# Kernel tuning notes

Measured on AMD Instinct MI355X. Metric: run time of the kernel, lower is better.

The kernel has to match this reference:

```python
"""Hybrid YOCO-style decoder trunk: 2 multi-scale causal pooling layers, then 2 multi-head
latent attention (MLA) layers that all read one shared latent K/V, macaron SwiGLU pairs in
every layer, RMSNorm pre-normalisation, final RMSNorm.

Inputs: x (BATCH, SEQ, D_MODEL) float32 plus learned parameters.
Output: (BATCH, SEQ, D_MODEL).
"""
import jax, jax.numpy as jnp
from jax import lax

D_MODEL = 1024
BATCH = 2
SEQ = 16384
DEPTH = 4

N_A_LAYERS = DEPTH // 2
N_B_LAYERS = DEPTH - N_A_LAYERS

POOL_WINDOWS = (2, 4, 8, 16)
N_POOL_GROUPS = len(POOL_WINDOWS)
POOL_GROUP = D_MODEL // N_POOL_GROUPS

N_HEADS = 16
QK_NOPE_DIM = 128
QK_ROPE_DIM = 64
QK_DIM = QK_NOPE_DIM + QK_ROPE_DIM
V_DIM = 128
Q_LORA_RANK = 256
KV_LORA_RANK = 128
ROPE_THETA = 10000.0
Q_BLOCK = 128

D_FF = 2816
RMS_EPS = 1e-6


def rmsnorm(x, g):
    xf = x.astype(jnp.float32)
    y = xf * lax.rsqrt(jnp.mean(xf * xf, axis=-1, keepdims=True) + RMS_EPS)
    return (y * g.astype(jnp.float32)).astype(x.dtype)


def swiglu(u, wg, wu, wd):
    return (jax.nn.silu(u @ wg) * (u @ wu)) @ wd


def rope_tables(seq):
    pos = jnp.arange(seq, dtype=jnp.float32)
    inv_freq = ROPE_THETA ** (-jnp.arange(0, QK_ROPE_DIM, 2, dtype=jnp.float32) / QK_ROPE_DIM)
    ang = pos[:, None] * inv_freq[None, :]
    return jnp.cos(ang), jnp.sin(ang)


def apply_rope(x, cos, sin):
    half = x.shape[-1] // 2
    x1, x2 = x[..., :half], x[..., half:]
    c, s = cos.astype(x.dtype), sin.astype(x.dtype)
    return jnp.concatenate([x1 * c - x2 * s, x1 * s + x2 * c], axis=-1)


def pool_mixer(u, w_groups, scale):
    """u (B,S,D); w_groups (G,Dg,Dg); scale (D,). Causal trailing-window mean minus token."""
    B, S, D = u.shape
    uf = u.astype(jnp.float32)
    c = jnp.cumsum(uf, axis=1)
    count = jnp.arange(1, S + 1, dtype=jnp.float32)[None, :, None]
    outs = []
    for g, w in enumerate(POOL_WINDOWS):
        sl = slice(g * POOL_GROUP, (g + 1) * POOL_GROUP)
        cg = c[..., sl]
        lag = jnp.pad(cg, ((0, 0), (w, 0), (0, 0)))[:, :S]
        mean = (cg - lag) / jnp.minimum(count, float(w))
        outs.append(mean - uf[..., sl])
    y = jnp.stack(outs, axis=2).astype(u.dtype)
    z = jnp.einsum('bsgc,gcd->bsgd', y, w_groups).reshape(B, S, D)
    return z * scale


def mla_shared_kv(h, kv_in_norm, w_dkv, ckv_norm, w_uk, w_uv, cos, sin):
    """Shared latent K/V from the residual stream after the last mixer-A layer."""
    u = rmsnorm(h, kv_in_norm)
    kv_a = u @ w_dkv
    c_kv = rmsnorm(kv_a[..., :KV_LORA_RANK], ckv_norm)
    k_rope = apply_rope(kv_a[..., KV_LORA_RANK:], cos[None], sin[None])
    k_nope = jnp.einsum('bsr,rhd->bshd', c_kv, w_uk)
    v = jnp.einsum('bsr,rhd->bshd', c_kv, w_uv)
    return k_nope, k_rope, v


def mla_attention(u, q_lora_norm, w_dq, w_uq, w_o, k_nope, k_rope, v, cos, sin):
    """Causal MLA with per-layer query side over shared K/V; swept in 128-query blocks."""
    B, S, _ = u.shape
    cq = rmsnorm(u @ w_dq, q_lora_norm)
    q = jnp.einsum('bsr,rhd->bshd', cq, w_uq)
    q_nope = q[..., :QK_NOPE_DIM]
    q_rope = apply_rope(q[..., QK_NOPE_DIM:], cos[None, :, None], sin[None, :, None])
    nblk = S // Q_BLOCK
    qn = q_nope.reshape(B, nblk, Q_BLOCK, N_HEADS, QK_NOPE_DIM).transpose(1, 0, 2, 3, 4)
    qr = q_rope.reshape(B, nblk, Q_BLOCK, N_HEADS, QK_ROPE_DIM).transpose(1, 0, 2, 3, 4)
    scale = QK_DIM ** -0.5
    key_pos = jnp.arange(S)

    def block(args):
        i, qn_b, qr_b = args
        s = (jnp.einsum('bqhd,bkhd->bhqk', qn_b, k_nope)
             + jnp.einsum('bqhr,bkr->bhqk', qr_b, k_rope))
        s = s.astype(jnp.float32) * scale
        q_pos = i * Q_BLOCK + jnp.arange(Q_BLOCK)
        mask = key_pos[None, :] <= q_pos[:, None]
        s = jnp.where(mask[None, None], s, -jnp.inf)
        p = jax.nn.softmax(s, axis=-1).astype(v.dtype)
        return jnp.einsum('bhqk,bkhd->bqhd', p, v)

    o = lax.map(block, (jnp.arange(nblk), qn, qr))
    o = o.transpose(1, 0, 2, 3, 4).reshape(B, S, N_HEADS * V_DIM)
    return o @ w_o


def setup_inputs(seed: int = 0) -> dict:
    key = jax.random.key(seed)
    ks = jax.random.split(key, 32)
    f32 = jnp.float32

    def w(k, shape, fan_in):
        return jax.random.normal(k, shape, f32) * (fan_in ** -0.5)

    def gain(k, shape):
        return 1.0 + 0.02 * jax.random.normal(k, shape, f32)

    D, F, G, Dg = D_MODEL, D_FF, N_POOL_GROUPS, POOL_GROUP
    return {
        "x": jax.random.normal(ks[0], (BATCH, SEQ, D), f32),
        "ffn_pre_norm": gain(ks[1], (DEPTH, D)),
        "ffn_pre_wg": w(ks[2], (DEPTH, D, F), D),
        "ffn_pre_wu": w(ks[3], (DEPTH, D, F), D),
        "ffn_pre_wd": w(ks[4], (DEPTH, F, D), F),
        "mix_norm": gain(ks[5], (DEPTH, D)),
        "ffn_post_norm": gain(ks[6], (DEPTH, D)),
        "ffn_post_wg": w(ks[7], (DEPTH, D, F), D),
        "ffn_post_wu": w(ks[8], (DEPTH, D, F), D),
        "ffn_post_wd": w(ks[9], (DEPTH, F, D), F),
        "pool_w": w(ks[10], (N_A_LAYERS, G, Dg, Dg), Dg),
        "pool_scale": gain(ks[11], (N_A_LAYERS, D)),
        "kv_in_norm": gain(ks[12], (D,)),
        "w_dkv": w(ks[13], (D, KV_LORA_RANK + QK_ROPE_DIM), D),
        "ckv_norm": gain(ks[14], (KV_LORA_RANK,)),
        "w_uk": w(ks[15], (KV_LORA_RANK, N_HEADS, QK_NOPE_DIM), KV_LORA_RANK),
        "w_uv": w(ks[16], (KV_LORA_RANK, N_HEADS, V_DIM), KV_LORA_RANK),
        "q_lora_norm": gain(ks[17], (N_B_LAYERS, Q_LORA_RANK)),
        "w_dq": w(ks[18], (N_B_LAYERS, D, Q_LORA_RANK), D),
        "w_uq": w(ks[19], (N_B_LAYERS, Q_LORA_RANK, N_HEADS, QK_DIM), Q_LORA_RANK),
        "w_o": w(ks[20], (N_B_LAYERS, N_HEADS * V_DIM, D), N_HEADS * V_DIM),
        "final_norm": gain(ks[21], (D,)),
    }


def reference(x, ffn_pre_norm, ffn_pre_wg, ffn_pre_wu, ffn_pre_wd, mix_norm,
              ffn_post_norm, ffn_post_wg, ffn_post_wu, ffn_post_wd,
              pool_w, pool_scale, kv_in_norm, w_dkv, ckv_norm, w_uk, w_uv,
              q_lora_norm, w_dq, w_uq, w_o, final_norm):
    S = x.shape[1]
    cos, sin = rope_tables(S)
    h = x
    k_nope = k_rope = v = None
    for l in range(DEPTH):
        h = h + 0.5 * swiglu(rmsnorm(h, ffn_pre_norm[l]), ffn_pre_wg[l], ffn_pre_wu[l], ffn_pre_wd[l])
        u = rmsnorm(h, mix_norm[l])
        if l < N_A_LAYERS:
            h = h + pool_mixer(u, pool_w[l], pool_scale[l])
        else:
            j = l - N_A_LAYERS
            h = h + mla_attention(u, q_lora_norm[j], w_dq[j], w_uq[j], w_o[j],
                                  k_nope, k_rope, v, cos, sin)
        h = h + 0.5 * swiglu(rmsnorm(h, ffn_post_norm[l]), ffn_post_wg[l], ffn_post_wu[l], ffn_post_wd[l])
        if l == N_A_LAYERS - 1:
            k_nope, k_rope, v = mla_shared_kv(h, kv_in_norm, w_dkv, ckv_norm, w_uk, w_uv, cos, sin)
    return rmsnorm(h, final_norm)
```

## Files before the change

### kernel.hip

```cpp
#include <hip/hip_runtime.h>
#include <hip/hip_cooperative_groups.h>
#include <cstdio>
#include <cstdint>
namespace cg = cooperative_groups;
namespace pg8 {
#define PG8_LAS __attribute__((address_space(3)))
typedef unsigned short bf16_t;
typedef short bf16x8 __attribute__((ext_vector_type(8)));
typedef float f32x4 __attribute__((ext_vector_type(4)));
typedef unsigned u32x4 __attribute__((ext_vector_type(4)));
constexpr int BM = 256, BK = 64, HALF = 128, HTB = HALF * BK * 2  , STAGE_BYTES = 8 * HTB, NXCD = 8, WGM = 8;

__host__ __device__ __forceinline__ int lds_byte(int r, int c) { const int st = (r >> 4) * 2 + (c >> 5), rr = r & 15, cc = c & 31, ob = rr * 64 + cc * 2; return st * 1024 + (ob ^ (((ob >> 9) & 1) << 5)); }
__host__ __device__ __forceinline__ void stage_rc(int b, int& R, int& C) { const int st = b / 1024, sb = b % 1024, swz = sb ^ (((sb >> 9) & 1) << 5); R = (st >> 1) * 16 + swz / 64; C = (st & 1) * 32 + (swz % 64) / 2; }
__host__ __device__ __forceinline__ int perm32(int rho) { const int n = rho >> 4, i = rho & 15; return 8 * (i >> 2) + 4 * n + (i & 3); }

struct Unit { int pm, pn; };
struct Gemm { const bf16_t* A; const bf16_t* Bt; int M, N, K; };

struct StaticOrder {
    int nM, nN, nwg, G, c;
    __host__ __device__ void init(int M, int N, int G_, int c_) { nM = M / BM; nN = N / BM; nwg = nM * nN; G = G_; c = c_; }
    __host__ __device__ bool next(int i, Unit& u) const {
        const long L = (long)i * G + c; if (L >= nwg) return false;
// ... 240 lines not shown
#pragma unroll
        for (int ai = 0; ai < 2; ++ai)
#pragma unroll
            for (int m = 0; m < 4; ++m) {
                const size_t off = (size_t)(row0 + ai * 128 + m * 16) * D + col0;
#pragma unroll
                for (int bj = 0; bj < 2; ++bj) {
                    f32x4 b0, b1;
                    if (base32) { b0 = *(const f32x4*)(base32 + off + bj * 128); b1 = *(const f32x4*)(base32 + off + bj * 128 + 4); }
                    else { const u32x4 w = *(const u32x4*)(base16 + off + bj * 128); b0 = bf_lo4(w.x, w.y); b1 = bf_lo4(w.z, w.w); }
                    const f32x4 v0 = b0 + acc[ai][bj][m][0] * sc[bj][0], v1 = b1 + acc[ai][bj][m][1] * sc[bj][1];
                    u32x4 o; o.x = pk2(v0.x, v0.y); o.y = pk2(v0.z, v0.w); o.z = pk2(v1.x, v1.y); o.w = pk2(v1.z, v1.w);
                    *(u32x4*)(out + off + bj * 128) = o;
                }
                if (m & 1) asm volatile("" ::: "memory");
            }
    }
};
struct EpiF32 {
    static constexpr bool PERM = false, AFTER_DRAIN = false;
    float* O;
    __device__ __forceinline__ void operator()(const f32x4 (&acc)[2][2][4][2], const Unit& u, int wr, int wc, int fr, int fq) const {
        const int row0 = u.pm * 256 + wr * 64 + fr, col0 = wc * 32 + 4 * fq;
#pragma unroll
        for (int ai = 0; ai < 2; ++ai)
#pragma unroll
            for (int m = 0; m < 4; ++m)
#pragma unroll
                for (int bj = 0; bj < 2; ++bj)
#pragma unroll
                    for (int n = 0; n < 2; ++n) *(f32x4*)(O + (size_t)(row0 + ai * 128 + m * 16) * 256 + col0 + bj * 128 + n * 16) = acc[ai][bj][m][n];
    }
};
struct EpiQN {
    static constexpr bool PERM = true, AFTER_DRAIN = false;
    bf16_t* Q;
    __device__ __forceinline__ void operator()(const f32x4 (&acc)[2][2][4][2], const Unit& u, int wr, int wc, int fr, int fq) const {
        const int row0 = u.pm * 256 + wr * 64 + fr;
#pragma unroll
        for (int ai = 0; ai < 2; ++ai)
#pragma unroll
            for (int m = 0; m < 4; ++m)
#pragma unroll
                for (int bj = 0; bj < 2; ++bj) {
                    const f32x4 v0 = acc[ai][bj][m][0] * C2, v1 = acc[ai][bj][m][1] * C2;
                    u32x4 w; w.x = pk2(v0.x, v0.y); w.y = pk2(v0.z, v0.w); w.z = pk2(v1.x, v1.y); w.w = pk2(v1.z, v1.w);
                    *(u32x4*)(Q + (size_t)(row0 + ai * 128 + m * 16) * 3072 + (2 * u.pn + bj) * 192 + wc * 32 + 8 * fq) = w;
                }
    }
};
struct EpiQR {
    static constexpr bool PERM = true, AFTER_DRAIN = false;
    bf16_t* Q; const float* COS; const float* SIN;
    __device__ __forceinline__ void operator()(const f32x4 (&acc)[2][2][4][2], const Unit& u, int wr, int wc, int fr, int fq) const {
        const int row0 = u.pm * 256 + wr * 64 + fr;
        const int head = 4 * u.pn + wc, i0 = 8 * fq;
#pragma unroll
        for (int ai = 0; ai < 2; ++ai)
#pragma unroll
            for (int m = 0; m < 4; ++m) {
                const int row = row0 + ai * 128 + m * 16, pos = row & (S - 1);
                const f32x4 c0 = *(const f32x4*)(COS + pos * 32 + i0), c1 = *(const f32x4*)(COS + pos * 32 + i0 + 4);
                const f32x4 s0 = *(const f32x4*)(SIN + pos * 32 + i0), s1 = *(const f32x4*)(SIN + pos * 32 + i0 + 4);
                const f32x4 x1a = acc[ai][0][m][0], x1b = acc[ai][0][m][1], x2a = acc[ai][1][m][0], x2b = acc[ai][1][m][1];
                const f32x4 o1a = (x1a * c0 - x2a * s0) * C2, o1b = (x1b * c1 - x2b * s1) * C2;
                const f32x4 o2a = (x1a * s0 + x2a * c0) * C2, o2b = (x1b * s1 + x2b * c1) * C2;
                bf16_t* qp = Q + (size_t)row * 3072 + head * 192 + 128 + i0;
                u32x4 w; w.x = pk2(o1a.x, o1a.y); w.y = pk2(o1a.z, o1a.w); w.z = pk2(o1b.x, o1b.y); w.w = pk2(o1b.z, o1b.w);
                *(u32x4*)qp = w;
                w.x = pk2(o2a.x, o2a.y); w.y = pk2(o2a.z, o2a.w); w.z = pk2(o2b.x, o2b.y); w.w = pk2(o2b.z, o2b.w);
                *(u32x4*)(qp + 32) = w;
                asm volatile("" ::: "memory");
            }
    }
};
struct PoolOrder {
    int G, c;
    __device__ __forceinline__ bool next(int i, Unit& u) const { const int L = i * G + c; if (L >= 4 * (T / 256)) return false; u.pm = L; u.pn = L >> 7; return true; }
    __device__ __forceinline__ void a_ready(const Unit&) const {}
    __device__ __forceinline__ void done(const Unit&) const {}
};

__device__ __forceinline__ void transpose_item(const float* __restrict__ W, int ldw, bf16_t* WT, int ldt, LAS float* scr, int k0, int n0, int r0, int lane) {
#pragma unroll 8
    for (int i = 0; i < 32; ++i) { const int kk = 2 * i + (lane >> 5); scr[kk * 33 + (lane & 31)] = W[(size_t)(k0 + kk) * ldw + n0 + (lane & 31)]; }
    asm volatile("s_waitcnt lgkmcnt(0)" ::: "memory");
    const int c = lane & 7;
#pragma unroll
    for (int j = 0; j < 4; ++j) {
        const int n = (lane >> 3) + 8 * j; const LAS float* s = scr + (8 * c) * 33 + n;
        u32x4 o; o.x = pk2(s[0 * 33], s[1 * 33]); o.y = pk2(s[2 * 33], s[3 * 33]); o.z = pk2(s[4 * 33], s[5 * 33]); o.w = pk2(s[6 * 33], s[7 * 33]);
        *(u32x4*)(WT + (size_t)(r0 + n) * ldt + k0 + 8 * c) = o;
    }
    asm volatile("s_waitcnt lgkmcnt(0)" ::: "memory");
}

__device__ __forceinline__ void norm_phase(const float* src, const float* gain, bf16_t* dst, int gw, int NGW, int lane) {
    f32x4 g[4];
#pragma unroll
    for (int j = 0; j < 4; ++j) g[j] = ((const f32x4*)gain)[lane + 64 * j];
    for (int m = gw; m < T; m += NGW) {
        const f32x4* xr = (const f32x4*)(src + (size_t)m * D) + lane;
        f32x4 v[4]; float s = 0.f;
#pragma unroll
        for (int j = 0; j < 4; ++j) { v[j] = xr[64 * j]; s += dot4(v[j], v[j]); }
        const float rstd = 1.0f / sqrtf(wave_sum(s) * (1.0f / D) + RMS_EPS);
        u32x2* o8 = (u32x2*)(dst + (size_t)m * D) + lane;
#pragma unroll
        for (int j = 0; j < 4; ++j) { const f32x4 o = v[j] * rstd * g[j]; u32x2 w; w.x = pk2(o.x, o.y); w.y = pk2(o.z, o.w); o8[64 * j] = w; }
    }
}
__device__ __forceinline__ void norm_phase16(const bf16_t* src, const float* gain, bf16_t* dst, int gw, int NGW, int lane) {
    f32x4 g[4];
    g[0] = *(const f32x4*)(gain + 8 * lane); g[1] = *(const f32x4*)(gain + 8 * lane + 4); g[2] = *(const f32x4*)(gain + 512 + 8 * lane); g[3] = *(const f32x4*)(gain + 512 + 8 * lane + 4);
    for (int m0 = gw; m0 < T; m0 += 4 * NGW) {
        u32x4 wa[4], wb[4];
#pragma unroll
        for (int q = 0; q < 4; ++q) { const int m = m0 + q * NGW; if (m < T) { wa[q] = *(const u32x4*)(src + (size_t)m * D + 8 * lane); wb[q] = *(const u32x4*)(src + (size_t)m * D + 512 + 8 * lane); } }
// ... 85 lines not shown
}
__device__ __forceinline__ void pool_y_phase(const bf16_t* H, const float* gain, bf16_t* Y, LAS float* rs, int bid, int G, int tid, int lane, int wave) {
    for (int chunk = bid; chunk < T / 64; chunk += G) {
        const int t0 = chunk * 64, bstart = (t0 >> 14) << 14;
        for (int rr = wave; rr < 80; rr += NWAVES) {
            const int t = t0 - 16 + rr;
            float rstd = 0.f;
            if (t >= bstart) {
                const u32x4 wa = *(const u32x4*)(H + (size_t)t * D + 8 * lane), wb = *(const u32x4*)(H + (size_t)t * D + 512 + 8 * lane);
                const f32x4 a = bf_lo4(wa.x, wa.y), b = bf_lo4(wa.z, wa.w), c = bf_lo4(wb.x, wb.y), d = bf_lo4(wb.z, wb.w);
                rstd = 1.0f / sqrtf(wave_sum((dot4(a, a) + dot4(b, b)) + (dot4(c, c) + dot4(d, d))) * (1.0f / D) + RMS_EPS);
            }
            if (lane == 0) rs[rr] = rstd;
        }
        __syncthreads();
        {
            const int g = wave >> 1, idx = (wave & 1) * 64 + lane, oct = idx & 31, tq = idx >> 5;
            if (g == 0) pool_rows<2>(H, gain, Y, rs, t0, bstart, 0, oct, tq);
            else if (g == 1) pool_rows<4>(H, gain, Y, rs, t0, bstart, 1, oct, tq);
            else if (g == 2) pool_rows<8>(H, gain, Y, rs, t0, bstart, 2, oct, tq);
            else pool_rows<16>(H, gain, Y, rs, t0, bstart, 3, oct, tq);
        }
        __syncthreads();
    }
}

__device__ __forceinline__ int crow(int r, int hi) { return (r & 3) + 8 * (r >> 2) + 4 * hi; }
__device__ __forceinline__ bf16x8 pack8(const f32x16& x, int s) {
    u32x4 p; p.x = pk2(x[8 * s], x[8 * s + 1]); p.y = pk2(x[8 * s + 2], x[8 * s + 3]); p.z = pk2(x[8 * s + 4], x[8 * s + 5]); p.w = pk2(x[8 * s + 6], x[8 * s + 7]);
    return __builtin_bit_cast(bf16x8, p);
}
__device__ __forceinline__ void glds16(const void* gsrc, unsigned lds_dst) { unsigned keep;
    asm volatile("s_mov_b32 %0, m0\n\ts_mov_b32 m0, %2\n\ts_nop 0\n\tglobal_load_lds_dwordx4 %1, off\n\ts_mov_b32 m0, %0" : "=&s"(keep) : "v"(gsrc), "s"(lds_dst) : "memory"); }
#define SGB_VMASK 0x402
#define SCHEDB() __builtin_amdgcn_sched_barrier(0)
#define SGB_MV(nm, nv) do { _Pragma("unroll") for (int g_ = 0; g_ < (nm); ++g_) { __builtin_amdgcn_sched_group_barrier(0x008, 1, 0); __builtin_amdgcn_sched_group_barrier(SGB_VMASK, (nv), 0); } } while (0)
#define H_LOAD(kb, g, dst) do { _Pragma("unroll") for (int e_ = 0; e_ < 4; ++e_) { const int s_ = 4 * (g) + e_; \
        if (s_ < 8) dst[e_] = *(const LAS bf16x8*)(lds + ka[s_ & 1] + (512 * (s_ >> 1) + 12288 * (kb))); \
        else        dst[e_] = *(const LAS bf16x8*)(lds + kr[s_ - 8] + (8192 + 12288 * (kb))); } } while (0)
#define H_MMA(S, g, src) do { _Pragma("unroll") for (int e_ = 0; e_ < 4; ++e_) S = __builtin_amdgcn_mfma_f32_32x32x16_bf16(src[e_], qf[4 * (g) + e_], S, 0, 0, 0); } while (0)
#define HV_LOAD(h, c, dst) do { _Pragma("unroll") for (int k_ = 0; k_ < 2; ++k_) { \
        dst[2 * k_] = __builtin_amdgcn_ds_read_tr16_b64_v4i16((LAS s16x4*)(lds + va[0] + ((h) * 12288 + k_ * 4096 + 512 * (c)))); \
        dst[2 * k_ + 1] = __builtin_amdgcn_ds_read_tr16_b64_v4i16((LAS s16x4*)(lds + va[1] + ((h) * 12288 + k_ * 4096 + 2048 + 512 * (c)))); } } while (0)
#define HV_MMA(h, c, src) do { _Pragma("unroll") for (int k_ = 0; k_ < 2; ++k_) { \
        const bf16x8 vf_ = __builtin_shufflevector(src[2 * k_], src[2 * k_ + 1], 0, 1, 2, 3, 4, 5, 6, 7); \
        o[c] = __builtin_amdgcn_mfma_f32_32x32x16_bf16(vf_, pf[2 * (h) + k_], o[c], 0, 0, 0); } } while (0)
#define EXP8_PIN(S, lo) do { float e_[8]; _Pragma("unroll") for (int r_ = 0; r_ < 8; ++r_) e_[r_] = __builtin_amdgcn_exp2f(S[(lo) + r_]); \
        asm volatile("" : "+v"(e_[0]), "+v"(e_[1]), "+v"(e_[2]), "+v"(e_[3]), "+v"(e_[4]), "+v"(e_[5]), "+v"(e_[6]), "+v"(e_[7])); \
        _Pragma("unroll") for (int r_ = 0; r_ < 8; ++r_) S[(lo) + r_] = e_[r_]; } while (0)
__device__ __forceinline__ float half_max(const f32x16& x) {
    float m = fmaxf(fmaxf(x[0], x[1]), x[2]);
#pragma unroll
    for (int r = 3; r < 15; r += 2) m = fmaxf(fmaxf(m, x[r]), x[r + 1]);
    m = fmaxf(m, x[15]);
    return fmaxf(m, __shfl_xor(m, 32));
}
__device__ __forceinline__ bf16x8 scale_pf(bf16x8 p, float sc) {
    u32x4 u = __builtin_bit_cast(u32x4, p); u32x4 r;
#pragma unroll
    for (int i = 0; i < 4; ++i) { const float lo = __uint_as_float(u[i] << 16) * sc, hi = __uint_as_float(u[i] & 0xffff0000u) * sc; r[i] = pk2(lo, hi); }
    return __builtin_bit_cast(bf16x8, r);
}
__device__ __forceinline__ void attn_tile2(LAS unsigned char* lds, const bf16x8 (&qf)[12], f32x16& negm, f32x16 (&o)[4], float& mref, float& lsum,
                                           const unsigned (&ka)[2], const unsigned (&kr)[4], const unsigned (&va)[2], bool first, bool last, int qpos, int kb0) {
    f32x16 s0, s1;
    bf16x8 A0[4], A1[4], pf[4];
    s16x4 V0[4], V1[4];
    H_LOAD(0, 0, A0); H_LOAD(0, 1, A1);
    __builtin_amdgcn_s_setprio(1);
// ... 5 lines not shown
    H_LOAD(0, 2, A0); SCHEDB();
    H_MMA(s0, 1, A1); SCHEDB();
    H_LOAD(1, 0, A1); SCHEDB();
    H_MMA(s0, 2, A0); SCHEDB();
    __builtin_amdgcn_s_setprio(0);
    H_LOAD(1, 1, A0);
    if (last) {
        int ln = (int)__builtin_amdgcn_mbcnt_hi(~0u, __builtin_amdgcn_mbcnt_lo(~0u, 0u)); asm volatile("" : "+v"(ln));
        const int qp_ = qpos + (ln & 31), hi_ = ln >> 5;
#pragma unroll
        for (int r = 0; r < 16; ++r) { const int key = kb0 + crow(r, hi_); if (key > qp_) s0[r] = -INFINITY; }
    }
    {
        const float mx = half_max(s0);
        const bool need = (mx > 8.0f) || first;
        if (__builtin_amdgcn_ballot_w64(need) != 0ull) {
            const float dl = need ? mx : 0.f;
            const float sc = first ? 0.f : __builtin_amdgcn_exp2f(-dl);
            mref += dl; lsum *= sc;
#pragma unroll
            for (int r = 0; r < 16; ++r) { s0[r] -= dl; negm[r] = -mref; }
#pragma unroll
            for (int c = 0; c < 4; ++c)
#pragma unroll
                for (int r = 0; r < 16; ++r) o[c][r] *= sc;
        }
    }
    SCHEDB();
    __builtin_amdgcn_s_setprio(1);
    s1 = __builtin_amdgcn_mfma_f32_32x32x16_bf16(A1[0], qf[0], negm, 0, 0, 0);
#pragma unroll
    for (int e = 1; e < 4; ++e) s1 = __builtin_amdgcn_mfma_f32_32x32x16_bf16(A1[e], qf[e], s1, 0, 0, 0);
    EXP8_PIN(s0, 0);
    SGB_MV(4, 2);
    SCHEDB();
    H_LOAD(1, 2, A1); SCHEDB();
    H_MMA(s1, 1, A0);
    EXP8_PIN(s0, 8);
    SGB_MV(4, 2);
    SCHEDB();
    HV_LOAD(0, 0, V0); SCHEDB();
    H_MMA(s1, 2, A1);
    { float rs = 0.f;
#pragma unroll
      for (int r = 0; r < 16; ++r) rs += s0[r];
      lsum += rs; }
    pf[0] = pack8(s0, 0); pf[1] = pack8(s0, 1);
    asm volatile("" : "+v"(lsum));
    SGB_MV(4, 6);
    SCHEDB();
    __builtin_amdgcn_s_setprio(0);
    if (last) {
        int ln = (int)__builtin_amdgcn_mbcnt_hi(~0u, __builtin_amdgcn_mbcnt_lo(~0u, 0u)); asm volatile("" : "+v"(ln));
        const int qp_ = qpos + (ln & 31), hi_ = ln >> 5;
#pragma unroll
        for (int r = 0; r < 16; ++r) { const int key = kb0 + 32 + crow(r, hi_); if (key > qp_) s1[r] = -INFINITY; }
    }
    {
        const float mx = half_max(s1);
        const bool need = mx > 8.0f;
        if (__builtin_amdgcn_ballot_w64(need) != 0ull) {
            const float dl = need ? mx : 0.f;
            const float sc = __builtin_amdgcn_exp2f(-dl);
            mref += dl; lsum *= sc;
#pragma unroll
            for (int r = 0; r < 16; ++r) { s1[r] -= dl; negm[r] = -mref; }
#pragma unroll
            for (int c = 0; c < 4; ++c)
#pragma unroll
                for (int r = 0; r < 16; ++r) o[c][r] *= sc;
            pf[0] = scale_pf(pf[0], sc); pf[1] = scale_pf(pf[1], sc);
        }
    }
    SCHEDB();
    __builtin_amdgcn_s_setprio(1);
    HV_LOAD(0, 1, V1); SCHEDB();
    HV_MMA(0, 0, V0);
#pragma unroll
    for (int r = 0; r < 6; ++r) s1[r] = __builtin_amdgcn_exp2f(s1[r]);
    SGB_MV(2, 3);
    SCHEDB();
    HV_LOAD(0, 2, V0); SCHEDB();
    HV_MMA(0, 1, V1);
#pragma unroll
    for (int r = 6; r < 12; ++r) s1[r] = __builtin_amdgcn_exp2f(s1[r]);
    SGB_MV(2, 3);
    SCHEDB();
    HV_LOAD(0, 3, V1); SCHEDB();
    HV_MMA(0, 2, V0);
#pragma unroll
    for (int r = 12; r < 16; ++r) s1[r] = __builtin_amdgcn_exp2f(s1[r]);
    SGB_MV(2, 2);
    SCHEDB();
    HV_LOAD(1, 0, V0); SCHEDB();
    HV_MMA(0, 3, V1);
    { float rs = 0.f;
#pragma unroll
      for (int r = 0; r < 16; ++r) rs += s1[r];
      lsum += rs; }
    pf[2] = pack8(s1, 0); pf[3] = pack8(s1, 1);
    SGB_MV(2, 12);
    SCHEDB();
    HV_LOAD(1, 1, V1); SCHEDB(); HV_MMA(1, 0, V0); SCHEDB();
    HV_LOAD(1, 2, V0); SCHEDB(); HV_MMA(1, 1, V1); SCHEDB();
    HV_LOAD(1, 3, V1); SCHEDB(); HV_MMA(1, 2, V0); SCHEDB();
    HV_MMA(1, 3, V1); SCHEDB();
    __builtin_amdgcn_s_setprio(0);
}
__device__ __forceinline__ void attn_phase(LAS unsigned char* lds, const bf16_t* __restrict__ Q, const unsigned char* __restrict__ KIMG, bf16_t* __restrict__ OL, int bid, int G, int tid, int lane, int wave) {
    const int r32 = lane & 31, hi = lane >> 5;
    const unsigned ldsbase = (unsigned)(uintptr_t)lds;
    const unsigned th = lane >> 5, tblk = (lane >> 4) & 1, tq = (lane & 15) >> 2, tp = lane & 3;
    const unsigned kbase = 2048u * (r32 >> 3) + 64u * (r32 & 7) + 16u * (hi ^ ((r32 >> 2) & 3)), rbase = 128u * r32 + 16u * (hi ^ ((r32 >> 1) & 7));
    const unsigned vbase = 64u * (4 * th + tq) + 16u * ((2 * tblk + (tp >> 1)) ^ th) + 8u * (tp & 1);
#define ATT_WAITV(n) asm volatile("s_waitcnt vmcnt(" #n ")" ::: "memory")
#define ATT_BAR() do { asm volatile("" ::: "memory"); __builtin_amdgcn_s_barrier(); asm volatile("" ::: "memory"); } while (0)
    for (int j = 0;; ++j) {
        const int u = j * G + ((j & 1) ? (G - 1 - bid) : bid);
        if (u >= 2048) break;
        const int i = 511 - (u >> 2), b = (u >> 1) & 1, hg = u & 1;
        const int head = hg * 8 + wave, r0 = i * 32, NT = (r0 + 31) / 64 + 1;
        const bf16_t* qp = Q + ((size_t)(b * S + r0 + r32)) * 3072 + head * 192 + hi * 8;
        bf16x8 qf[12];
#pragma unroll
        for (int s = 0; s < 12; ++s) qf[s] = *(const bf16x8*)(qp + 16 * s);
        f32x16 o[4];
#pragma unroll
        for (int c = 0; c < 4; ++c)
#pragma unroll
            for (int r = 0; r < 16; ++r) o[c][r] = 0.f;
        float mref = 0.f, lsum = 0.f;
        f32x16 negm;
#pragma unroll
        for (int r = 0; r < 16; ++r) negm[r] = 0.f;
// ... 58 lines not shown
            const float* src = ((f & 1) ? (up ? a->in[8] : a->in[7]) : (up ? a->in[3] : a->in[2])) + (size_t)(f >> 1) * D * FF;
            transpose_item(src, FF, (bf16_t*)(ws + WS_WGU + (size_t)f * SZ_WGU), D, scr, kb * 64, n0, (n0 >> 7) * 256 + (n0 & 127) + (up ? 128 : 0), lane);
            continue;
        }
        it -= 2 * IT_G;
        if (it < IT_D) {
            const int f = it / 1408, rem = it % 1408, kb = rem / 32, nb = rem % 32;
            const float* src = ((f & 1) ? a->in[9] : a->in[4]) + (size_t)(f >> 1) * FF * D;
            transpose_item(src, D, (bf16_t*)(ws + WS_WD + (size_t)f * SZ_WD), FF, scr, kb * 64, nb * 32, nb * 32, lane);
            continue;
        }
        it -= IT_D;
        if (it < IT_P) {
            const int lg = it / 32, rem = it % 32, kb = rem / 8, nb = rem % 8;
            transpose_item(a->in[10] + (size_t)lg * 65536, 256, (bf16_t*)(ws + WS_WP + (size_t)(lg >> 2) * SZ_WP), 256, scr, kb * 64, nb * 32, (lg & 3) * 256 + nb * 32, lane);
            continue;
        }
        it -= IT_P;
        if (it < IT_KV) {
            const int kb = it / 6, nb = it % 6;
            transpose_item(a->in[13], 192, (bf16_t*)(ws + WS_WDKV), D, scr, kb * 64, nb * 32, nb * 32, lane);
            continue;
        }
        it -= IT_KV;
        if (it < IT_DQ) {
            const int jj = it / 128, rem = it % 128, kb = rem / 8, nb = rem % 8;
            transpose_item(a->in[18] + (size_t)jj * D * 256, 256, (bf16_t*)(ws + WS_WDQ + (size_t)jj * 524288), D, scr, kb * 64, nb * 32, nb * 32, lane);
            continue;
        }
        it -= IT_DQ;
        {
            const int jj = it / 128, rem = it % 128, kb = rem / 32, nb = rem % 32, head = nb >> 1, bj = nb & 1;
            transpose_item(a->in[19] + (size_t)jj * 256 * 3072, 3072, (bf16_t*)(ws + WS_WUQ + (size_t)jj * SZ_WUQ), 256, scr, kb * 64, head * 192 + 128 + 32 * bj,
                           2048 + (head >> 2) * 256 + bj * 128 + (head & 3) * 32, lane);
        }
    }
    { u32x4* z = (u32x4*)(ws + WS_WDKV + (size_t)192 * D * 2); const u32x4 zz = {0u, 0u, 0u, 0u};
      for (int i = bid * NTHREADS + tid; i < 64 * D * 2 / 16; i += G * NTHREADS) z[i] = zz; }
    for (int it = gw; it < 1024; it += NGW) {
        const int jj = it >> 9, h = (it >> 5) & 15, rb = (it >> 2) & 7, lb = it & 3, r32 = lane & 31, hi = lane >> 5;
        const float* qa = a->in[19] + (size_t)jj * 256 * 3072 + ((size_t)(rb * 32 + r32) * 16 + h) * 192 + 8 * hi;
        const float* kb = a->in[15] + ((size_t)(lb * 32 + r32) * 16 + h) * 128 + 8 * hi;
        f32x4 av[8][2], bv[8][2];
#pragma unroll
        for (int s = 0; s < 8; ++s) { av[s][0] = *(const f32x4*)(qa + 16 * s); av[s][1] = *(const f32x4*)(qa + 16 * s + 4); bv[s][0] = *(const f32x4*)(kb + 16 * s); bv[s][1] = *(const f32x4*)(kb + 16 * s + 4); }
        f32x16 acc;
#pragma unroll
        for (int r = 0; r < 16; ++r) acc[r] = 0.f;
#pragma unroll
        for (int s = 0; s < 8; ++s) {
            u32x4 pa, pb;
            pa.x = pk2(av[s][0].x, av[s][0].y); pa.y = pk2(av[s][0].z, av[s][0].w); pa.z = pk2(av[s][1].x, av[s][1].y); pa.w = pk2(av[s][1].z, av[s][1].w);
            pb.x = pk2(bv[s][0].x, bv[s][0].y); pb.y = pk2(bv[s][0].z, bv[s][0].w); pb.z = pk2(bv[s][1].x, bv[s][1].y); pb.w = pk2(bv[s][1].z, bv[s][1].w);
            acc = __builtin_amdgcn_mfma_f32_32x32x16_bf16(__builtin_bit_cast(bf16x8, pa), __builtin_bit_cast(bf16x8, pb), acc, 0, 0, 0);
        }
        bf16_t* dst = (bf16_t*)(ws + WS_WUQ + (size_t)jj * SZ_WUQ) + (size_t)(h * 128 + lb * 32 + r32) * 256 + rb * 32 + 4 * hi;
#pragma unroll
        for (int g4 = 0; g4 < 4; ++g4) { u32x2 w; w.x = pk2(acc[4 * g4], acc[4 * g4 + 1]); w.y = pk2(acc[4 * g4 + 2], acc[4 * g4 + 3]); *(u32x2*)(dst + 8 * g4) = w; }
    }
    for (int it = gw; it < 4096; it += NGW) {
        const int jj = it >> 11, h = (it >> 7) & 15, lb = (it >> 5) & 3, nb = it & 31, r32 = lane & 31, hi = lane >> 5;
        const float* va = a->in[16] + ((size_t)(lb * 32 + r32) * 16 + h) * 128 + 8 * hi;
        const float* ob = a->in[20] + (size_t)jj * 2048 * 1024 + (size_t)(h * 128 + 8 * hi) * 1024 + nb * 32 + r32;
        f32x16 acc;
#pragma unroll
        for (int r = 0; r < 16; ++r) acc[r] = 0.f;
#pragma unroll 2
        for (int s = 0; s < 8; ++s) {
            const f32x4 a0 = *(const f32x4*)(va + 16 * s), a1 = *(const f32x4*)(va + 16 * s + 4);
            float bq[8];
#pragma unroll
            for (int q = 0; q < 8; ++q) bq[q] = ob[(size_t)(16 * s + q) * 1024];
            u32x4 pa, pb;
            pa.x = pk2(a0.x, a0.y); pa.y = pk2(a0.z, a0.w); pa.z = pk2(a1.x, a1.y); pa.w = pk2(a1.z, a1.w);
            pb.x = pk2(bq[0], bq[1]); pb.y = pk2(bq[2], bq[3]); pb.z = pk2(bq[4], bq[5]); pb.w = pk2(bq[6], bq[7]);
            acc = __builtin_amdgcn_mfma_f32_32x32x16_bf16(__builtin_bit_cast(bf16x8, pa), __builtin_bit_cast(bf16x8, pb), acc, 0, 0, 0);
        }
        bf16_t* dst = (bf16_t*)(ws + WS_WOV + (size_t)jj * SZ_WOV) + (size_t)(nb * 32 + r32) * 2048 + h * 128 + lb * 32 + 4 * hi;
#pragma unroll
        for (int g4 = 0; g4 < 4; ++g4) { u32x2 w; w.x = pk2(acc[4 * g4], acc[4 * g4 + 1]); w.y = pk2(acc[4 * g4 + 2], acc[4 * g4 + 3]); *(u32x2*)(dst + 8 * g4) = w; }
    }
    { float* COS = (float*)(ws + WS_COS); float* SIN = (float*)(ws + WS_SIN);
      for (int idx = bid * NTHREADS + tid; idx < S * 32; idx += G * NTHREADS) {
          const int pos = idx >> 5, i = idx & 31;
          const float invf = exp2f(-(float)i * (13.287712379549449f / 32.0f));
          const float ang = (float)pos * invf;
          double xr = (double)ang * 0.15915494309189535; xr -= __builtin_rint(xr);
          const float rev = (float)xr;
          COS[idx] = __builtin_amdgcn_cosf(rev); SIN[idx] = __builtin_amdgcn_sinf(rev);
      } }
    norm_phase(a->in[0], a->in[1], (bf16_t*)(ws + WS_R1), gw, NGW, lane);
}

constexpr size_t WS_BAR = WS_END;
__device__ __forceinline__ unsigned xcc_id() { return (unsigned)__builtin_amdgcn_s_getreg((3 << 11) | 20) & 0xFu; }
__device__ __forceinline__ void grid_bar(unsigned* bar, unsigned k, unsigned x, unsigned nloc, unsigned nx) {
    asm volatile("s_waitcnt vmcnt(0) lgkmcnt(0)" ::: "memory");
    __syncthreads();
    if (threadIdx.x == 0) {
        const unsigned old = __hip_atomic_fetch_add(bar + 16 + x, 1u, __ATOMIC_RELAXED, __HIP_MEMORY_SCOPE_AGENT);
        if (old + 1u == k * nloc) {
            __builtin_amdgcn_fence(__ATOMIC_RELEASE, "agent");
            asm volatile("s_waitcnt vmcnt(0)" ::: "memory");
            __hip_atomic_fetch_add(bar, 1u, __ATOMIC_RELAXED, __HIP_MEMORY_SCOPE_AGENT);
        }
        while (__hip_atomic_load(bar, __ATOMIC_RELAXED, __HIP_MEMORY_SCOPE_AGENT) < k * nx) __builtin_amdgcn_s_sleep(1);
        __builtin_amdgcn_fence(__ATOMIC_ACQUIRE, "agent");
        asm volatile("s_waitcnt vmcnt(0)" ::: "memory");
    }
    __syncthreads();
}
#define GSYNC() do { ++bar_k; grid_bar((unsigned*)(((ArgsP)__builtin_amdgcn_kernarg_segment_ptr())->ws + WS_BAR), (unsigned)bar_k, bar_x, bar_nloc, bar_nx); } while (0)
typedef const __attribute__((address_space(4))) Args* ArgsP;
#define PHASE_IDS() int tid = threadIdx.x; asm volatile("" : "+v"(tid)); const int lane = tid & 63, wave = __builtin_amdgcn_readfirstlane(tid >> 6); \
    int bid_l = blockIdx.x, G_l = gridDim.x; asm volatile("" : "+s"(bid_l), "+s"(G_l)); const int bid = bid_l, G = G_l, gw = bid * NWAVES + wave, NGW = G * NWAVES; \
    ArgsP ap = (ArgsP)__builtin_amdgcn_kernarg_segment_ptr(); asm volatile("" : "+s"(ap)); unsigned char* ws = ap->ws; float* Hout = ap->out; bf16_t* Hb = (bf16_t*)((unsigned char*)ap->out + 67108864);     \
    (void)lane; (void)gw; (void)NGW; (void)ws; (void)bid; (void)G; (void)Hout; (void)Hb;
__global__ void __launch_bounds__(NTHREADS, 2) yoco_fwd(Args a) {
    extern __shared__ __attribute__((aligned(16))) unsigned char lds_raw[];
    LAS unsigned char* lds = (LAS unsigned char*)lds_raw;
    const unsigned bar_x = xcc_id();
    if (threadIdx.x == 0) __hip_atomic_fetch_add((unsigned*)(a.ws + WS_BAR) + 32 + bar_x, 1u, __ATOMIC_RELAXED, __HIP_MEMORY_SCOPE_AGENT);
    { PHASE_IDS(); prologue_phase(ap, lds, gw, NGW, lane, wave, tid, bid, G); }
    cg::this_grid().sync();
    int bar_k = 0;
    unsigned bar_nloc = 1, bar_nx = 0;
    { const unsigned* cen = (const unsigned*)(a.ws + WS_BAR) + 32;
#pragma unroll
      for (unsigned j = 0; j < 16; ++j) { const unsigned c = __hip_atomic_load(cen + j, __ATOMIC_RELAXED, __HIP_MEMORY_SCOPE_AGENT); bar_nx += (c > 0u) ? 1u : 0u; if (j == bar_x) bar_nloc = c; } }
    for (int f = 0; f < 8; ++f) {
        const int l = f >> 1;
        { PHASE_IDS(); pg8::Gemm g{(const bf16_t*)(ws + WS_R1), (const bf16_t*)(ws + WS_WGU + (size_t)f * SZ_WGU), T, 2 * FF, D}; pg8::StaticOrder So; So.init(T, 2 * FF, G, bid);
          EpiSwiGLU E{(bf16_t*)(ws + WS_R3)}; pg8::gemm_phase<EpiSwiGLU, pg8::StaticOrder, true, true>(lds, g, So, E); }
        GSYNC();
        { PHASE_IDS(); pg8::Gemm g{(const bf16_t*)(ws + WS_R3), (const bf16_t*)(ws + WS_WD + (size_t)f * SZ_WD), T, D, FF}; pg8::StaticOrder So; So.init(T, D, G, bid);
          EpiResidB<true, 0x7fffffff> E{(f == 0 ? ap->in[0] : (const float*)nullptr), Hb, Hb, nullptr}; pg8::gemm_phase<EpiResidB<true, 0x7fffffff>, pg8::StaticOrder, true, true>(lds, g, So, E); }
        GSYNC();
        if ((f & 1) == 0) {
            if (l < 2) {
                { PHASE_IDS(); pool_y_phase(Hb, ap->in[5] + l * D, (bf16_t*)(ws + WS_R3), (LAS float*)lds, bid, G, tid, lane, wave); }
                GSYNC();
                { PHASE_IDS(); pg8::Gemm g{(const bf16_t*)(ws + WS_R3), (const bf16_t*)(ws + WS_WP + (size_t)l * SZ_WP), 4 * T, D, 256}; PoolOrder So{G, bid};
                  EpiResidB<false, 127> E{nullptr, Hb, Hb, ap->in[11] + l * D}; pg8::gemm_phase<EpiResidB<false, 127>, PoolOrder, true, true>(lds, g, So, E); }
                GSYNC();
            } else {
                const int jj = l - 2;
                { PHASE_IDS(); norm_phase16(Hb, ap->in[5] + l * D, (bf16_t*)(ws + WS_R1), gw, NGW, lane); }
                GSYNC();
                { PHASE_IDS(); pg8::Gemm g{(const bf16_t*)(ws + WS_R1), (const bf16_t*)(ws + WS_WDQ + (size_t)jj * 524288), T, 256, D}; pg8::StaticOrder So; So.init(T, 256, G, bid);
                  EpiF32 E{(float*)(ws + WS_RAW)}; pg8::gemm_phase<EpiF32, pg8::StaticOrder, true, true>(lds, g, So, E); }
                GSYNC();
                { PHASE_IDS(); cq_norm_phase((const float*)(ws + WS_RAW), ap->in[17] + jj * 256, (bf16_t*)(ws + WS_CQ), gw, NGW, lane); }
                GSYNC();
                { PHASE_IDS(); pg8::Gemm g{(const bf16_t*)(ws + WS_CQ), (const bf16_t*)(ws + WS_WUQ + (size_t)jj * SZ_WUQ), T, 2048, 256}; pg8::StaticOrder So; So.init(T, 2048, G, bid);
                  EpiQN E{(bf16_t*)(ws + WS_R3)}; pg8::gemm_phase<EpiQN, pg8::StaticOrder, true, true>(lds, g, So, E); }
                { PHASE_IDS(); pg8::Gemm g{(const bf16_t*)(ws + WS_CQ), (const bf16_t*)(ws + WS_WUQ + (size_t)jj * SZ_WUQ + (size_t)2048 * 256 * 2), T, 1024, 256}; pg8::StaticOrder So; So.init(T, 1024, G, bid);
                  EpiQR E{(bf16_t*)(ws + WS_R3), (const float*)(ws + WS_COS), (const float*)(ws + WS_SIN)}; pg8::gemm_phase<EpiQR, pg8::StaticOrder, true, true>(lds, g, So, E); }
                GSYNC();
                { PHASE_IDS(); attn_phase(lds, (const bf16_t*)(ws + WS_R3), ws + WS_KIMG, (bf16_t*)(ws + WS_R1), bid, G, tid, lane, wave); }
                GSYNC();
                { PHASE_IDS(); pg8::Gemm g{(const bf16_t*)(ws + WS_R1), (const bf16_t*)(ws + WS_WOV + (size_t)jj * SZ_WOV), T, D, 2048}; pg8::StaticOrder So; So.init(T, D, G, bid);
                  EpiResidB<false, 0x7fffffff> E{nullptr, Hb, Hb, nullptr}; pg8::gemm_phase<EpiResidB<false, 0x7fffffff>, pg8::StaticOrder, true, true>(lds, g, So, E); }
                GSYNC();
            }
            { PHASE_IDS(); norm_phase16(Hb, ap->in[6] + l * D, (bf16_t*)(ws + WS_R1), gw, NGW, lane); }
            GSYNC();
        } else {
            if (l == 1) {
                { PHASE_IDS(); norm_phase16(Hb, ap->in[12], (bf16_t*)(ws + WS_R1), gw, NGW, lane); }
                GSYNC();
                { PHASE_IDS(); pg8::Gemm g{(const bf16_t*)(ws + WS_R1), (const bf16_t*)(ws + WS_WDKV), T, 256, D}; pg8::StaticOrder So; So.init(T, 256, G, bid);
                  EpiF32 E{(float*)(ws + WS_RAW)}; pg8::gemm_phase<EpiF32, pg8::StaticOrder, true, true>(lds, g, So, E); }
                GSYNC();
                { PHASE_IDS(); kv_prep_phase((const float*)(ws + WS_RAW), ap->in[14], (const float*)(ws + WS_COS), (const float*)(ws + WS_SIN), ws + WS_KIMG, gw, NGW, lane); }
            }
            if (l < 3) { { PHASE_IDS(); norm_phase16(Hb, ap->in[1] + (l + 1) * D, (bf16_t*)(ws + WS_R1), gw, NGW, lane); } GSYNC(); }
        }
    }
    { PHASE_IDS();
      u32x4 fa[16], fb[16];
#pragma unroll
      for (int k = 0; k < 16; ++k) { const int m = gw + k * NGW; if (m < T) { fa[k] = *(const u32x4*)(Hb + (size_t)m * D + 8 * lane); fb[k] = *(const u32x4*)(Hb + (size_t)m * D + 512 + 8 * lane); } }
      GSYNC();
      const float* gain = ap->in[21];
      f32x4 g4[4];
      g4[0] = *(const f32x4*)(gain + 8 * lane); g4[1] = *(const f32x4*)(gain + 8 * lane + 4); g4[2] = *(const f32x4*)(gain + 512 + 8 * lane); g4[3] = *(const f32x4*)(gain + 512 + 8 * lane + 4);
#pragma unroll
      for (int k = 0; k < 16; ++k) { const int m = gw + k * NGW; if (m < T) {
          f32x4 v[4]; v[0] = bf_lo4(fa[k].x, fa[k].y); v[1] = bf_lo4(fa[k].z, fa[k].w); v[2] = bf_lo4(fb[k].x, fb[k].y); v[3] = bf_lo4(fb[k].z, fb[k].w);
          float sq = 0.f;
#pragma unroll
          for (int jx = 0; jx < 4; ++jx) sq += dot4(v[jx], v[jx]);
          const float rstd = 1.0f / sqrtf(wave_sum(sq) * (1.0f / D) + RMS_EPS);
          float* orow = Hout + (size_t)m * D;
          *(f32x4*)(orow + 8 * lane) = v[0] * rstd * g4[0]; *(f32x4*)(orow + 8 * lane + 4) = v[1] * rstd * g4[1];
          *(f32x4*)(orow + 512 + 8 * lane) = v[2] * rstd * g4[2]; *(f32x4*)(orow + 512 + 8 * lane + 4) = v[3] * rstd * g4[3]; } }
    }
}

extern "C" void kernel_launch(void* const* d_in, const int* in_sizes, int n_in, void* d_out, int out_size, void* d_ws, size_t ws_size, hipStream_t stream) {
    static int grid_blocks = 0;
    if (grid_blocks == 0) {
        if (n_in != 22 || out_size != T * D || ws_size < WS_END + 256) { fprintf(stderr, "kernel_launch: unexpected shapes (n_in %d out %d ws %zu need %zu)\n", n_in, out_size, ws_size, (size_t)WS_END); grid_blocks = -1; return; }
        int dev = 0, cus = 0, per_cu = 0;
        hipGetDevice(&dev);
        hipDeviceGetAttribute(&cus, hipDeviceAttributeMultiprocessorCount, dev);
        if (hipFuncSetAttribute((const void*)yoco_fwd, hipFuncAttributeMaxDynamicSharedMemorySize, LDS_BYTES) != hipSuccess) { fprintf(stderr, "kernel_launch: hipFuncSetAttribute failed\n"); }
        hipOccupancyMaxActiveBlocksPerMultiprocessor(&per_cu, (const void*)yoco_fwd, NTHREADS, LDS_BYTES);
        if (per_cu < 1) { fprintf(stderr, "kernel_launch: occupancy query says %d blocks per CU\n", per_cu); per_cu = 1; }
        grid_blocks = cus;
        if ((long)cus * NWAVES * 16 < T) { fprintf(stderr, "kernel_launch: this build needs >= %d workgroups (final norm holds 16 rows per wave); device has %d CUs\n", T / (NWAVES * 16), cus); grid_blocks = -1; return; }
        (void)hipGetLastError();
    }
    if (grid_blocks < 0) return;
    if (hipMemsetAsync((unsigned char*)d_ws + WS_BAR, 0, 256, stream) != hipSuccess) { fprintf(stderr, "kernel_launch: memset of the barrier word failed\n"); return; }
    Args a{};
    for (int i = 0; i < 22; ++i) a.in[i] = (const float*)d_in[i];
    a.out = (float*)d_out; a.ws = (unsigned char*)d_ws;
    void* args[] = {&a};
    hipError_t e = hipLaunchCooperativeKernel((const void*)yoco_fwd, dim3(grid_blocks), dim3(NTHREADS), args, LDS_BYTES, stream);
    if (e != hipSuccess) fprintf(stderr, "cooperative launch failed: %s (grid %d)\n", hipGetErrorString(e), grid_blocks);
}
```

Baseline: 10.45 ms.

## Fold q-lora RMSNorm into down-projection epilogue and up-projection weights

The separate cq_norm phase and its grid barrier are removed. The q down-projection epilogue now writes bf16 unnormalised latents plus per-row partial sums of squares. The norm gain is folded into the pre-transposed W_uq weights, and the per-row rstd is applied in the Q up-projection epilogues. This saves an fp32 round trip through the workspace and one grid sync per MLA layer, at the cost of bf16 rounding before normalisation and extra small loads in the epilogues. The attention kernel's sched_group_barrier hints are also dropped.

After: 10.40 ms. About the same (-0.5%).

```diff
diff --git a/kernel.hip b/kernel.hip
--- a/kernel.hip
+++ b/kernel.hip
@@ -296,26 +296,52 @@
                     for (int n = 0; n < 2; ++n) *(f32x4*)(O + (size_t)(row0 + ai * 128 + m * 16) * 256 + col0 + bj * 128 + n * 16) = acc[ai][bj][m][n];
     }
 };
+struct EpiCQ {
+    static constexpr bool PERM = false, AFTER_DRAIN = false;
+    bf16_t* O; float* ssq;
+    __device__ __forceinline__ void operator()(const f32x4 (&acc)[2][2][4][2], const Unit& u, int wr, int wc, int fr, int fq) const {
+        const int row0 = u.pm * 256 + wr * 64 + fr, col0 = wc * 32 + 4 * fq;
+#pragma unroll
+        for (int ai = 0; ai < 2; ++ai)
+#pragma unroll
+            for (int m = 0; m < 4; ++m) {
+                const int row = row0 + ai * 128 + m * 16;
+                float part = 0.f;
+#pragma unroll
+                for (int bj = 0; bj < 2; ++bj)
+#pragma unroll
+                    for (int n = 0; n < 2; ++n) { const f32x4 v = acc[ai][bj][m][n]; part += dot4(v, v);
+                        u32x2 w; w.x = pk2(v.x, v.y); w.y = pk2(v.z, v.w); *(u32x2*)(O + (size_t)row * 256 + col0 + bj * 128 + n * 16) = w; }
+                part += __shfl_xor(part, 16); part += __shfl_xor(part, 32);
+                if (fq == 0) ssq[(size_t)row * 4 + wc] = part;
+            }
+    }
+};
+__device__ __forceinline__ float rstd4q(const float* ssq, int row) {
+    const f32x4 a = *(const f32x4*)(ssq + (size_t)row * 4);
+    return 1.0f / sqrtf(((a.x + a.y) + (a.z + a.w)) * (1.0f / 256.0f) + RMS_EPS); }
 struct EpiQN {
     static constexpr bool PERM = true, AFTER_DRAIN = false;
-    bf16_t* Q;
+    bf16_t* Q; const float* ssq;
     __device__ __forceinline__ void operator()(const f32x4 (&acc)[2][2][4][2], const Unit& u, int wr, int wc, int fr, int fq) const {
         const int row0 = u.pm * 256 + wr * 64 + fr;
 #pragma unroll
         for (int ai = 0; ai < 2; ++ai)
 #pragma unroll
-            for (int m = 0; m < 4; ++m)
+            for (int m = 0; m < 4; ++m) {
+                const float rs = rstd4q(ssq, row0 + ai * 128 + m * 16) * C2;
 #pragma unroll
                 for (int bj = 0; bj < 2; ++bj) {
-                    const f32x4 v0 = acc[ai][bj][m][0] * C2, v1 = acc[ai][bj][m][1] * C2;
+                    const f32x4 v0 = acc[ai][bj][m][0] * rs, v1 = acc[ai][bj][m][1] * rs;
                     u32x4 w; w.x = pk2(v0.x, v0.y); w.y = pk2(v0.z, v0.w); w.z = pk2(v1.x, v1.y); w.w = pk2(v1.z, v1.w);
                     *(u32x4*)(Q + (size_t)(row0 + ai * 128 + m * 16) * 3072 + (2 * u.pn + bj) * 192 + wc * 32 + 8 * fq) = w;
                 }
+            }
     }
 };
 struct EpiQR {
     static constexpr bool PERM = true, AFTER_DRAIN = false;
-    bf16_t* Q; const float* COS; const float* SIN;
+    bf16_t* Q; const float* COS; const float* SIN; const float* ssq;
     __device__ __forceinline__ void operator()(const f32x4 (&acc)[2][2][4][2], const Unit& u, int wr, int wc, int fr, int fq) const {
         const int row0 = u.pm * 256 + wr * 64 + fr;
         const int head = 4 * u.pn + wc, i0 = 8 * fq;
@@ -327,8 +353,9 @@
                 const f32x4 c0 = *(const f32x4*)(COS + pos * 32 + i0), c1 = *(const f32x4*)(COS + pos * 32 + i0 + 4);
                 const f32x4 s0 = *(const f32x4*)(SIN + pos * 32 + i0), s1 = *(const f32x4*)(SIN + pos * 32 + i0 + 4);
                 const f32x4 x1a = acc[ai][0][m][0], x1b = acc[ai][0][m][1], x2a = acc[ai][1][m][0], x2b = acc[ai][1][m][1];
-                const f32x4 o1a = (x1a * c0 - x2a * s0) * C2, o1b = (x1b * c1 - x2b * s1) * C2;
-                const f32x4 o2a = (x1a * s0 + x2a * c0) * C2, o2b = (x1b * s1 + x2b * c1) * C2;
+                const float rs = rstd4q(ssq, row) * C2;
+                const f32x4 o1a = (x1a * c0 - x2a * s0) * rs, o1b = (x1b * c1 - x2b * s1) * rs;
+                const f32x4 o2a = (x1a * s0 + x2a * c0) * rs, o2b = (x1b * s1 + x2b * c1) * rs;
                 bf16_t* qp = Q + (size_t)row * 3072 + head * 192 + 128 + i0;
                 u32x4 w; w.x = pk2(o1a.x, o1a.y); w.y = pk2(o1a.z, o1a.w); w.z = pk2(o1b.x, o1b.y); w.w = pk2(o1b.z, o1b.w);
                 *(u32x4*)qp = w;
@@ -345,9 +372,9 @@
     __device__ __forceinline__ void done(const Unit&) const {}
 };
 
-__device__ __forceinline__ void transpose_item(const float* __restrict__ W, int ldw, bf16_t* WT, int ldt, LAS float* scr, int k0, int n0, int r0, int lane) {
+__device__ __forceinline__ void transpose_item(const float* __restrict__ W, int ldw, bf16_t* WT, int ldt, LAS float* scr, int k0, int n0, int r0, int lane, const float* gk = nullptr) {
 #pragma unroll 8
-    for (int i = 0; i < 32; ++i) { const int kk = 2 * i + (lane >> 5); scr[kk * 33 + (lane & 31)] = W[(size_t)(k0 + kk) * ldw + n0 + (lane & 31)]; }
+    for (int i = 0; i < 32; ++i) { const int kk = 2 * i + (lane >> 5); scr[kk * 33 + (lane & 31)] = W[(size_t)(k0 + kk) * ldw + n0 + (lane & 31)] * (gk ? gk[k0 + kk] : 1.0f); }
     asm volatile("s_waitcnt lgkmcnt(0)" ::: "memory");
     const int c = lane & 7;
 #pragma unroll
@@ -499,9 +526,7 @@
 }
 __device__ __forceinline__ void glds16(const void* gsrc, unsigned lds_dst) { unsigned keep;
     asm volatile("s_mov_b32 %0, m0\n\ts_mov_b32 m0, %2\n\ts_nop 0\n\tglobal_load_lds_dwordx4 %1, off\n\ts_mov_b32 m0, %0" : "=&s"(keep) : "v"(gsrc), "s"(lds_dst) : "memory"); }
-#define SGB_VMASK 0x402
 #define SCHEDB() __builtin_amdgcn_sched_barrier(0)
-#define SGB_MV(nm, nv) do { _Pragma("unroll") for (int g_ = 0; g_ < (nm); ++g_) { __builtin_amdgcn_sched_group_barrier(0x008, 1, 0); __builtin_amdgcn_sched_group_barrier(SGB_VMASK, (nv), 0); } } while (0)
 #define H_LOAD(kb, g, dst) do { _Pragma("unroll") for (int e_ = 0; e_ < 4; ++e_) { const int s_ = 4 * (g) + e_; \
         if (s_ < 8) dst[e_] = *(const LAS bf16x8*)(lds + ka[s_ & 1] + (512 * (s_ >> 1) + 12288 * (kb))); \
         else        dst[e_] = *(const LAS bf16x8*)(lds + kr[s_ - 8] + (8192 + 12288 * (kb))); } } while (0)
@@ -573,12 +598,10 @@
 #pragma unroll
     for (int e = 1; e < 4; ++e) s1 = __builtin_amdgcn_mfma_f32_32x32x16_bf16(A1[e], qf[e], s1, 0, 0, 0);
     EXP8_PIN(s0, 0);
-    SGB_MV(4, 2);
     SCHEDB();
     H_LOAD(1, 2, A1); SCHEDB();
     H_MMA(s1, 1, A0);
     EXP8_PIN(s0, 8);
-    SGB_MV(4, 2);
     SCHEDB();
     HV_LOAD(0, 0, V0); SCHEDB();
     H_MMA(s1, 2, A1);
@@ -588,7 +611,6 @@
       lsum += rs; }
     pf[0] = pack8(s0, 0); pf[1] = pack8(s0, 1);
     asm volatile("" : "+v"(lsum));
-    SGB_MV(4, 6);
     SCHEDB();
     __builtin_amdgcn_s_setprio(0);
     if (last) {
@@ -619,19 +641,16 @@
     HV_MMA(0, 0, V0);
 #pragma unroll
     for (int r = 0; r < 6; ++r) s1[r] = __builtin_amdgcn_exp2f(s1[r]);
-    SGB_MV(2, 3);
     SCHEDB();
     HV_LOAD(0, 2, V0); SCHEDB();
     HV_MMA(0, 1, V1);
 #pragma unroll
     for (int r = 6; r < 12; ++r) s1[r] = __builtin_amdgcn_exp2f(s1[r]);
-    SGB_MV(2, 3);
     SCHEDB();
     HV_LOAD(0, 3, V1); SCHEDB();
     HV_MMA(0, 2, V0);
 #pragma unroll
     for (int r = 12; r < 16; ++r) s1[r] = __builtin_amdgcn_exp2f(s1[r]);
-    SGB_MV(2, 2);
     SCHEDB();
     HV_LOAD(1, 0, V0); SCHEDB();
     HV_MMA(0, 3, V1);
@@ -640,7 +659,6 @@
       for (int r = 0; r < 16; ++r) rs += s1[r];
       lsum += rs; }
     pf[2] = pack8(s1, 0); pf[3] = pack8(s1, 1);
-    SGB_MV(2, 12);
     SCHEDB();
     HV_LOAD(1, 1, V1); SCHEDB(); HV_MMA(1, 0, V0); SCHEDB();
     HV_LOAD(1, 2, V0); SCHEDB(); HV_MMA(1, 1, V1); SCHEDB();
@@ -765,7 +783,7 @@
         {
             const int jj = it / 128, rem = it % 128, kb = rem / 32, nb = rem % 32, head = nb >> 1, bj = nb & 1;
             transpose_item(a->in[19] + (size_t)jj * 256 * 3072, 3072, (bf16_t*)(ws + WS_WUQ + (size_t)jj * SZ_WUQ), 256, scr, kb * 64, head * 192 + 128 + 32 * bj,
-                           2048 + (head >> 2) * 256 + bj * 128 + (head & 3) * 32, lane);
+                           2048 + (head >> 2) * 256 + bj * 128 + (head & 3) * 32, lane, a->in[17] + jj * 256);
         }
     }
     { u32x4* z = (u32x4*)(ws + WS_WDKV + (size_t)192 * D * 2); const u32x4 zz = {0u, 0u, 0u, 0u};
@@ -789,7 +807,8 @@
         }
         bf16_t* dst = (bf16_t*)(ws + WS_WUQ + (size_t)jj * SZ_WUQ) + (size_t)(h * 128 + lb * 32 + r32) * 256 + rb * 32 + 4 * hi;
 #pragma unroll
-        for (int g4 = 0; g4 < 4; ++g4) { u32x2 w; w.x = pk2(acc[4 * g4], acc[4 * g4 + 1]); w.y = pk2(acc[4 * g4 + 2], acc[4 * g4 + 3]); *(u32x2*)(dst + 8 * g4) = w; }
+        for (int g4 = 0; g4 < 4; ++g4) { const f32x4 gq = *(const f32x4*)(a->in[17] + jj * 256 + rb * 32 + 4 * hi + 8 * g4);
+            u32x2 w; w.x = pk2(acc[4 * g4] * gq.x, acc[4 * g4 + 1] * gq.y); w.y = pk2(acc[4 * g4 + 2] * gq.z, acc[4 * g4 + 3] * gq.w); *(u32x2*)(dst + 8 * g4) = w; }
     }
     for (int it = gw; it < 4096; it += NGW) {
         const int jj = it >> 11, h = (it >> 7) & 15, lb = (it >> 5) & 3, nb = it & 31, r32 = lane & 31, hi = lane >> 5;
@@ -826,6 +845,7 @@
 }
 
 constexpr size_t WS_BAR = WS_END;
+constexpr size_t WS_SSQ = WS_END + 256;
 __device__ __forceinline__ unsigned xcc_id() { return (unsigned)__builtin_amdgcn_s_getreg((3 << 11) | 20) & 0xFu; }
 __device__ __forceinline__ void grid_bar(unsigned* bar, unsigned k, unsigned x, unsigned nloc, unsigned nx) {
     asm volatile("s_waitcnt vmcnt(0) lgkmcnt(0)" ::: "memory");
@@ -881,14 +901,12 @@
                 { PHASE_IDS(); norm_phase16(Hb, ap->in[5] + l * D, (bf16_t*)(ws + WS_R1), gw, NGW, lane); }
                 GSYNC();
                 { PHASE_IDS(); pg8::Gemm g{(const bf16_t*)(ws + WS_R1), (const bf16_t*)(ws + WS_WDQ + (size_t)jj * 524288), T, 256, D}; pg8::StaticOrder So; So.init(T, 256, G, bid);
-                  EpiF32 E{(float*)(ws + WS_RAW)}; pg8::gemm_phase<EpiF32, pg8::StaticOrder, true, true>(lds, g, So, E); }
-                GSYNC();
-                { PHASE_IDS(); cq_norm_phase((const float*)(ws + WS_RAW), ap->in[17] + jj * 256, (bf16_t*)(ws + WS_CQ), gw, NGW, lane); }
+                  EpiCQ E{(bf16_t*)(ws + WS_CQ), (float*)(ws + WS_SSQ) + (size_t)jj * T * 4}; pg8::gemm_phase<EpiCQ, pg8::StaticOrder, true, true>(lds, g, So, E); }
                 GSYNC();
                 { PHASE_IDS(); pg8::Gemm g{(const bf16_t*)(ws + WS_CQ), (const bf16_t*)(ws + WS_WUQ + (size_t)jj * SZ_WUQ), T, 2048, 256}; pg8::StaticOrder So; So.init(T, 2048, G, bid);
-                  EpiQN E{(bf16_t*)(ws + WS_R3)}; pg8::gemm_phase<EpiQN, pg8::StaticOrder, true, true>(lds, g, So, E); }
+                  EpiQN E{(bf16_t*)(ws + WS_R3), (const float*)(ws + WS_SSQ) + (size_t)jj * T * 4}; pg8::gemm_phase<EpiQN, pg8::StaticOrder, true, true>(lds, g, So, E); }
                 { PHASE_IDS(); pg8::Gemm g{(const bf16_t*)(ws + WS_CQ), (const bf16_t*)(ws + WS_WUQ + (size_t)jj * SZ_WUQ + (size_t)2048 * 256 * 2), T, 1024, 256}; pg8::StaticOrder So; So.init(T, 1024, G, bid);
-                  EpiQR E{(bf16_t*)(ws + WS_R3), (const float*)(ws + WS_COS), (const float*)(ws + WS_SIN)}; pg8::gemm_phase<EpiQR, pg8::StaticOrder, true, true>(lds, g, So, E); }
+                  EpiQR E{(bf16_t*)(ws + WS_R3), (const float*)(ws + WS_COS), (const float*)(ws + WS_SIN), (const float*)(ws + WS_SSQ) + (size_t)jj * T * 4}; pg8::gemm_phase<EpiQR, pg8::StaticOrder, true, true>(lds, g, So, E); }
                 GSYNC();
                 { PHASE_IDS(); attn_phase(lds, (const bf16_t*)(ws + WS_R3), ws + WS_KIMG, (bf16_t*)(ws + WS_R1), bid, G, tid, lane, wave); }
                 GSYNC();
@@ -934,7 +952,7 @@
 extern "C" void kernel_launch(void* const* d_in, const int* in_sizes, int n_in, void* d_out, int out_size, void* d_ws, size_t ws_size, hipStream_t stream) {
     static int grid_blocks = 0;
     if (grid_blocks == 0) {
-        if (n_in != 22 || out_size != T * D || ws_size < WS_END + 256) { fprintf(stderr, "kernel_launch: unexpected shapes (n_in %d out %d ws %zu need %zu)\n", n_in, out_size, ws_size, (size_t)WS_END); grid_blocks = -1; return; }
+        if (n_in != 22 || out_size != T * D || ws_size < WS_END + 256 + 2 * (size_t)T * 16) { fprintf(stderr, "kernel_launch: unexpected shapes (n_in %d out %d ws %zu need %zu)\n", n_in, out_size, ws_size, (size_t)WS_END); grid_blocks = -1; return; }
         int dev = 0, cus = 0, per_cu = 0;
         hipGetDevice(&dev);
         hipDeviceGetAttribute(&cus, hipDeviceAttributeMultiprocessorCount, dev);
```
